# Kernel tuning notes

Hardware: AMD Instinct MI355X
Metric: run time of the kernel (lower is better)

## Reference

```python
"""Hybrid chunk-causal streaming-encoder trunk.

DEPTH layers, each one pre-RMSNorm mixer sub-layer with a residual add. The
normalised input goes through ONE combined input projection whose columns are
partitioned among three parallel branches:
  A) forgetting attention (FoX): softmax attention with a data-dependent
     cumulative log-forget-gate bias, per-frame causal, no rotary;
  B) Mamba-2 SSD: grouped B/C, causal depthwise conv on x|B|C, chunked scan,
     D skip, gated grouped RMSNorm with SiLU(z);
  C) differential attention: (softmax1 - lambda * softmax2) V with learned
     lambda, per-head RMSNorm, partial rotary (first quarter of head dims),
     block-causal chunk mask.
A and C carry their own SiLU gate path (Mamba-block widening); B uses its z.
Each branch is projected to D_MODEL, the three are merged by per-channel
sigmoid gates computed from the normalised input, then one output projection.
A final RMSNorm follows the last layer.

Input  x: (BATCH, SEQ, D_MODEL) float32
Output  : (BATCH, SEQ, D_MODEL)
"""
import math
import jax
import jax.numpy as jnp
from jax import lax
import numpy as np

D_MODEL = 1024
BATCH = 16
SEQ = 2048
DEPTH = 2

CHUNK = 64
Q_BLOCK = 128
N_BRANCH = 3
BRANCH_W = D_MODEL
EPS = 1e-6

FOX_HD = 64
FOX_HEADS = BRANCH_W // FOX_HD

SSM_HD = 64
SSM_HEADS = BRANCH_W // SSM_HD
SSM_W = SSM_HEADS * SSM_HD
SSM_GROUPS = 4
SSM_STATE = 128
SSM_CONV_K = 4
SSM_CONV_DIM = SSM_W + 2 * SSM_GROUPS * SSM_STATE

DIFF_HD = 64
DIFF_HEADS = BRANCH_W // (2 * DIFF_HD)
DIFF_QK_W = DIFF_HEADS * 2 * DIFF_HD
DIFF_V_W = DIFF_HEADS * 2 * DIFF_HD
ROPE_THETA = 500000.0
ROT_DIM = DIFF_HD // 4

SPLIT_SIZES = (
    BRANCH_W, BRANCH_W, BRANCH_W, FOX_HEADS, BRANCH_W,
    SSM_W, SSM_CONV_DIM, SSM_HEADS,
    DIFF_QK_W, DIFF_QK_W, DIFF_V_W, DIFF_V_W,
    N_BRANCH * D_MODEL,
)
N_IN = sum(SPLIT_SIZES)


def rmsnorm(x, w):
    x32 = x.astype(jnp.float32)
    y = x32 * lax.rsqrt(jnp.mean(x32 * x32, axis=-1, keepdims=True) + EPS)
    return (y * w.astype(jnp.float32)).astype(x.dtype)


def partial_rope(x, cos, sin):
    half = ROT_DIM // 2
    x1 = x[..., :half]
    x2 = x[..., half:ROT_DIM]
    rest = x[..., ROT_DIM:]
    rot = jnp.concatenate([x1 * cos - x2 * sin, x2 * cos + x1 * sin], axis=-1)
    return jnp.concatenate([rot.astype(x.dtype), rest], axis=-1)


def causal_depthwise_conv(u, w, b):
    y = lax.conv_general_dilated(
        u, w[:, None, :].astype(u.dtype), window_strides=(1,),
        padding=[(SSM_CONV_K - 1, 0)], dimension_numbers=('NWC', 'WIO', 'NWC'),
        feature_group_count=u.shape[-1])
    return y + b


def forgetting_attention(q, k, v, log_f):
    L = q.shape[2]
    F = jnp.cumsum(log_f, axis=-1)
    scale = q.shape[-1] ** -0.5
    outs = []
    for i in range(L // Q_BLOCK):
        q0, q1 = i * Q_BLOCK, (i + 1) * Q_BLOCK
        s = jnp.einsum('bhqd,bhkd->bhqk', q[:, :, q0:q1], k[:, :, :q1]).astype(jnp.float32) * scale
        s = s + F[:, :, q0:q1, None] - F[:, :, None, :q1]
        tq = jnp.arange(q0, q1)[:, None]
        tk = jnp.arange(q1)[None, :]
        s = jnp.where(tk <= tq, s, -jnp.inf)
        p = jax.nn.softmax(s, axis=-1).astype(v.dtype)
        outs.append(jnp.einsum('bhqk,bhkd->bhqd', p, v[:, :, :q1]))
    return jnp.concatenate(outs, axis=2)


def differential_attention(q, k, v, lam):
    L = q.shape[3]
    scale = q.shape[-1] ** -0.5
    outs = []
    for i in range(L // Q_BLOCK):
        q0, q1 = i * Q_BLOCK, (i + 1) * Q_BLOCK
        s = jnp.einsum('bhcqd,bhckd->bhcqk', q[:, :, :, q0:q1], k[:, :, :, :q1]).astype(jnp.float32) * scale
        cq = (jnp.arange(q0, q1) // CHUNK)[:, None]
        ck = (jnp.arange(q1) // CHUNK)[None, :]
        s = jnp.where(ck <= cq, s, -jnp.inf)
        p = jax.nn.softmax(s, axis=-1)
        a = (p[:, :, 0] - lam * p[:, :, 1]).astype(v.dtype)
        outs.append(jnp.einsum('bhqk,bhkd->bhqd', a, v[:, :, :q1]))
    return jnp.concatenate(outs, axis=2)


def ssd_scan(x, dt, a, b, c):
    bsz, L, H, P = x.shape
    G, N = b.shape[-2], b.shape[-1]
    nc = L // CHUNK
    hg = H // G
    x = x.reshape(bsz, nc, CHUNK, G, hg, P)
    dt = dt.reshape(bsz, nc, CHUNK, G, hg)
    b = b.reshape(bsz, nc, CHUNK, G, N)
    c = c.reshape(bsz, nc, CHUNK, G, N)
    xdt = x * dt[..., None].astype(x.dtype)
    a_cs = jnp.cumsum(dt * a.reshape(G, hg), axis=2)
    seg = a_cs[:, :, :, None] - a_cs[:, :, None, :]
    tril = jnp.tril(jnp.ones((CHUNK, CHUNK), dtype=bool))[:, :, None, None]
    decay = jnp.exp(jnp.where(tril, seg, -jnp.inf))
    cb = jnp.einsum('bclgn,bcsgn->bclsg', c, b)
    y_diag = jnp.einsum('bclsg,bclsgh,bcsghp->bclghp', cb, decay, xdt)
    decay_states = jnp.exp(a_cs[:, :, -1:] - a_cs)
    states = jnp.einsum('bcsgn,bcsgh,bcsghp->bcghpn', b, decay_states, xdt)
    chunk_decay = jnp.exp(a_cs[:, :, -1])

    def step(h, inp):
        st, dec = inp
        h_new = h * dec[..., None, None] + st
        return h_new, h

    init = jnp.zeros((bsz, G, hg, P, N), dtype=states.dtype)
    _, prev = lax.scan(step, init, (states.swapaxes(0, 1), chunk_decay.swapaxes(0, 1)))
    prev = prev.swapaxes(0, 1)
    y_off = jnp.einsum('bclgn,bcghpn,bclgh->bclghp', c, prev, jnp.exp(a_cs))
    return (y_diag + y_off).reshape(bsz, L, H, P)


def hybrid_layer(x, layer, norm_w, w_in, b_forget, conv_w, conv_b, dt_bias, a_log,
                 d_skip, ssm_norm_w, diff_lambda, subln_w, w_branch, w_out, cos, sin):
    bsz, L, _ = x.shape
    h = rmsnorm(x, norm_w)
    proj = jnp.einsum('bld,de->ble', h, w_in)
    split_points = np.cumsum(SPLIT_SIZES)[:-1].tolist()
    (fq, fk, fv, ff, fg, sz, sxbc, sdt, dq, dk, dv, dg, mg) = jnp.split(proj, split_points, axis=-1)

    def heads(t, n, d):
        return t.reshape(bsz, L, n, d).transpose(0, 2, 1, 3)
    log_f = jax.nn.log_sigmoid((ff + b_forget).astype(jnp.float32)).transpose(0, 2, 1)
    o_a = forgetting_attention(heads(fq, FOX_HEADS, FOX_HD), heads(fk, FOX_HEADS, FOX_HD),
                               heads(fv, FOX_HEADS, FOX_HD), log_f)
    y_a = o_a.transpose(0, 2, 1, 3).reshape(bsz, L, BRANCH_W) * jax.nn.silu(fg)

    xbc = jax.nn.silu(causal_depthwise_conv(sxbc, conv_w, conv_b))
    gn = SSM_GROUPS * SSM_STATE
    xs, bs, cs = jnp.split(xbc, [SSM_W, SSM_W + gn], axis=-1)
    dt = jax.nn.softplus((sdt + dt_bias).astype(jnp.float32))
    a = -jnp.exp(a_log.astype(jnp.float32))
    xh = xs.reshape(bsz, L, SSM_HEADS, SSM_HD)
    y = ssd_scan(xh, dt, a, bs.reshape(bsz, L, SSM_GROUPS, SSM_STATE),
                 cs.reshape(bsz, L, SSM_GROUPS, SSM_STATE))
    y = (y + xh * d_skip[:, None]).reshape(bsz, L, SSM_W)
    yg = (y * jax.nn.silu(sz)).reshape(bsz, L, SSM_GROUPS, SSM_W // SSM_GROUPS)
    y_b = rmsnorm(yg, jnp.ones((SSM_W // SSM_GROUPS,), jnp.float32)).reshape(bsz, L, SSM_W) * ssm_norm_w

    q = partial_rope(dq.reshape(bsz, L, DIFF_HEADS, 2, DIFF_HD), cos, sin).transpose(0, 2, 3, 1, 4)
    k = partial_rope(dk.reshape(bsz, L, DIFF_HEADS, 2, DIFF_HD), cos, sin).transpose(0, 2, 3, 1, 4)
    v = heads(dv, DIFF_HEADS, 2 * DIFF_HD)
    lam_init = 0.8 - 0.6 * math.exp(-0.3 * layer)
    lp = diff_lambda.astype(jnp.float32)
    lam = jnp.exp(jnp.sum(lp[0] * lp[1])) - jnp.exp(jnp.sum(lp[2] * lp[3])) + lam_init
    o_c = differential_attention(q, k, v, lam)
    o_c = rmsnorm(o_c, subln_w) * (1.0 - lam_init)
    y_c = o_c.transpose(0, 2, 1, 3).reshape(bsz, L, DIFF_V_W) * jax.nn.silu(dg)

    gates = jax.nn.sigmoid(mg).reshape(bsz, L, N_BRANCH, D_MODEL)
    branches = jnp.stack([y_a, y_b, y_c], axis=2)
    proj_br = jnp.einsum('blnw,nwd->blnd', branches, w_branch)
    merged = jnp.sum(gates * proj_br, axis=2)
    return x + jnp.einsum('bld,de->ble', merged, w_out)


def setup_inputs(seed: int = 0) -> dict:
    key = jax.random.key(seed)
    ks = jax.random.split(key, 16)
    f32 = jnp.float32
    x = jax.random.normal(ks[0], (BATCH, SEQ, D_MODEL), f32)
    norm_w = 1.0 + 0.02 * jax.random.normal(ks[1], (DEPTH, D_MODEL), f32)
    w_in = jax.random.normal(ks[2], (DEPTH, D_MODEL, N_IN), f32) * D_MODEL ** -0.5
    b_forget = jax.random.uniform(ks[3], (DEPTH, FOX_HEADS), f32, minval=1.0, maxval=4.0)
    conv_w = jax.random.normal(ks[4], (DEPTH, SSM_CONV_K, SSM_CONV_DIM), f32) * SSM_CONV_K ** -0.5
    conv_b = 0.01 * jax.random.normal(ks[5], (DEPTH, SSM_CONV_DIM), f32)
    dt0 = jnp.exp(jax.random.uniform(ks[6], (DEPTH, SSM_HEADS), f32,
                                     minval=math.log(1e-3), maxval=math.log(1e-1)))
    dt_bias = dt0 + jnp.log(-jnp.expm1(-dt0))
    a_log = jnp.log(jax.random.uniform(ks[7], (DEPTH, SSM_HEADS), f32, minval=1.0, maxval=16.0))
    d_skip = 1.0 + 0.02 * jax.random.normal(ks[8], (DEPTH, SSM_HEADS), f32)
    ssm_norm_w = 1.0 + 0.02 * jax.random.normal(ks[9], (DEPTH, SSM_W), f32)
    diff_lambda = 0.1 * jax.random.normal(ks[10], (DEPTH, 4, DIFF_HD), f32)
    subln_w = 1.0 + 0.02 * jax.random.normal(ks[11], (DEPTH, 2 * DIFF_HD), f32)
    w_branch = jax.random.normal(ks[12], (DEPTH, N_BRANCH, BRANCH_W, D_MODEL), f32) * BRANCH_W ** -0.5
    w_out = jax.random.normal(ks[13], (DEPTH, D_MODEL, D_MODEL), f32) * D_MODEL ** -0.5
    final_norm_w = 1.0 + 0.02 * jax.random.normal(ks[14], (D_MODEL,), f32)
    return {'x': x, 'norm_w': norm_w, 'w_in': w_in, 'b_forget': b_forget, 'conv_w': conv_w,
            'conv_b': conv_b, 'dt_bias': dt_bias, 'a_log': a_log, 'd_skip': d_skip,
            'ssm_norm_w': ssm_norm_w, 'diff_lambda': diff_lambda, 'subln_w': subln_w,
            'w_branch': w_branch, 'w_out': w_out, 'final_norm_w': final_norm_w}


def reference(x, norm_w, w_in, b_forget, conv_w, conv_b, dt_bias, a_log, d_skip,
              ssm_norm_w, diff_lambda, subln_w, w_branch, w_out, final_norm_w):
    L = x.shape[1]
    pos = jnp.arange(L, dtype=jnp.float32)
    inv_freq = ROPE_THETA ** (-jnp.arange(0, ROT_DIM, 2, dtype=jnp.float32) / ROT_DIM)
    ang = pos[:, None] * inv_freq[None, :]
    cos = jnp.cos(ang)[:, None, None, :]
    sin = jnp.sin(ang)[:, None, None, :]
    for layer in range(DEPTH):
        x = hybrid_layer(x, layer, norm_w[layer], w_in[layer], b_forget[layer], conv_w[layer],
                         conv_b[layer], dt_bias[layer], a_log[layer], d_skip[layer],
                         ssm_norm_w[layer], diff_lambda[layer], subln_w[layer],
                         w_branch[layer], w_out[layer], cos, sin)
    return rmsnorm(x, final_norm_w)
```

## Files before the change

### kernel.hip

```cpp
#include <hip/hip_runtime.h>
#include <hip/hip_cooperative_groups.h>
#include <cstdio>
#include <cstdint>
#include <cstddef>
#include <cmath>
namespace cg = cooperative_groups;
namespace pg8 {
#define PG8_LAS __attribute__((address_space(3)))
typedef unsigned short bf16_t;
typedef short bf16x8 __attribute__((ext_vector_type(8)));
typedef float f32x4 __attribute__((ext_vector_type(4)));
typedef unsigned u32x4 __attribute__((ext_vector_type(4)));
constexpr int BM = 256, BK = 64, HALF = 128, HTB = HALF * BK * 2  , STAGE_BYTES = 8 * HTB, NXCD = 8, WGM = 8;

__host__ __device__ __forceinline__ int lds_byte(int r, int c) { const int st = (r >> 4) * 2 + (c >> 5), rr = r & 15, cc = c & 31, ob = rr * 64 + cc * 2; return st * 1024 + (ob ^ (((ob >> 9) & 1) << 5)); }
__host__ __device__ __forceinline__ void stage_rc(int b, int& R, int& C) { const int st = b / 1024, sb = b % 1024, swz = sb ^ (((sb >> 9) & 1) << 5); R = (st >> 1) * 16 + swz / 64; C = (st & 1) * 32 + (swz % 64) / 2; }
__host__ __device__ __forceinline__ int perm32(int rho) { const int n = rho >> 4, i = rho & 15; return 8 * (i >> 2) + 4 * n + (i & 3); }

struct Unit { int pm, pn; };
struct Gemm { const bf16_t* A; const bf16_t* Bt; int M, N, K, lda; };

struct StaticOrder {
    int nM, nN, nwg, G, c;
    __host__ __device__ void init(int M, int N, int G_, int c_) { nM = M / BM; nN = N / BM; nwg = nM * nN; G = G_; c = c_; }
// ... 196 lines not shown
#pragma unroll
                for (int m = 0; m < 4; ++m)
#pragma unroll
                    for (int n = 0; n < 2; ++n) acc[a][b][m][n] = (f32x4){0.f, 0.f, 0.f, 0.f};
        cur = nxt; cA = nA; cB = nB; ++ui;
        if constexpr (ALIGN_EPI) { if (wr == 1) PG8_BAR; }
    }
    PG8_WAIT_V(0);
    if constexpr (!ALIGN_EPI) { if (wr == 0) PG8_BAR; }
    PG8_BAR;
    if constexpr (Epi::AFTER_DRAIN) { E.fused(acc, cur, wr, wc, fr, fq, lds, wid, lane); S.done(cur); }
#undef PG8_SA
#undef PG8_SB
#undef PG8_STAGE
#undef PG8_LDA
#undef PG8_LDB
#undef PG8_MMA
#undef PG8_WAIT_V
#undef PG8_WAIT_L
#undef PG8_BAR
#undef PG8_SCHED
}
}

#define LAS __attribute__((address_space(3)))
typedef unsigned short bf16_t;
typedef short bf16x8 __attribute__((ext_vector_type(8)));
typedef short v4i16_t __attribute__((ext_vector_type(4)));
typedef float f32x4 __attribute__((ext_vector_type(4)));
typedef float f32x16 __attribute__((ext_vector_type(16)));
typedef unsigned u32x4 __attribute__((ext_vector_type(4)));
typedef unsigned u32x2 __attribute__((ext_vector_type(2)));
typedef float f32x2 __attribute__((ext_vector_type(2)));

constexpr int DM = 1024, SEQ = 2048, NBATCH = 16, MT = NBATCH * SEQ;
constexpr int GB = 4, TG = GB * SEQ, NGRP = NBATCH / GB;
constexpr int LDP = pg8::LDP, NP = 14592, NIN = 14368;
constexpr int C_FQ = 0, C_FK = 1024, C_FV = 2048, C_FG = 3072, C_SZ = 4096, C_XBC = 5120, C_DQ = 7168, C_DK = 8192, C_DV = 9216, C_DG = 10240, C_MG = 11264;
constexpr float EPS = 1e-6f, LOG2E = 1.4426950408889634f, C2 = 0.125f * 1.4426950408889634f;
constexpr int NTHR = 512, NWAVES = 8;
constexpr int LDS_BYTES = 147456, LDS_MISC = 131072 + 8192;

constexpr size_t WS_CTR = 0, WS_BAR = 32768, WS_ROPE = 65536, WS_LAM = WS_ROPE + 131072, WS_WIN = 1u << 20;
constexpr size_t WS_WBR = WS_WIN + (size_t)2 * NP * 1024 * 2;
constexpr size_t WS_WOUT = WS_WBR + (size_t)6 * 1024 * 1024 * 2;
constexpr size_t WS_H = WS_WOUT + (size_t)2 * 1024 * 1024 * 2;
constexpr size_t WS_PROJ = WS_H + (size_t)MT * 1024 * 2;
constexpr size_t WS_SMALL = WS_PROJ + (size_t)TG * LDP * 2;
constexpr size_t WS_F2 = WS_SMALL + (size_t)TG * 32 * 4;
constexpr size_t WS_CD = WS_F2 + (size_t)GB * 16 * SEQ * 4;
constexpr size_t WS_M32 = WS_CD + 65536;
constexpr size_t WS_M16 = WS_M32 + (size_t)TG * 1024 * 4;
constexpr size_t WS_ST = WS_M16 + (size_t)TG * 1024 * 2;
constexpr size_t WS_END = WS_ST + (size_t)GB * 32 * 16 * 8192 * 4;

struct Args { const float* in[15]; float* out; unsigned char* ws; };

__device__ __forceinline__ unsigned f2bf(float f) { unsigned u = __builtin_bit_cast(unsigned, f); return (u + 0x7fffu + ((u >> 16) & 1u)) >> 16; }
__device__ __forceinline__ unsigned pk2(float lo, float hi) { return pg8::cvt_pk_bf16(lo, hi); }
__device__ __forceinline__ float bflo(unsigned w) { return __uint_as_float(w << 16); }
__device__ __forceinline__ float bfhi(unsigned w) { return __uint_as_float(w & 0xffff0000u); }
__device__ __forceinline__ float bf1(bf16_t b) { return __uint_as_float(((unsigned)b) << 16); }
__device__ __forceinline__ float lx_xor(float v, int mask, int lane) { return __int_as_float(__builtin_amdgcn_ds_bpermute((lane ^ mask) << 2, __float_as_int(v))); }
__device__ __forceinline__ float lx_up(float v, int d, int lane) { return __int_as_float(__builtin_amdgcn_ds_bpermute((lane - d) << 2, __float_as_int(v))); }
__device__ __forceinline__ float wave_sum(float v, int lane) {
#pragma unroll
    for (int o = 1; o < 64; o <<= 1) v += lx_xor(v, o, lane);
    return v;
}
__device__ __forceinline__ int crow(int r, int hi) { return (r & 3) + 8 * (r >> 2) + 4 * hi; }
#define LDS_WAIT() asm volatile("s_waitcnt lgkmcnt(0)" ::: "memory")
#define THREAD_IDS() int lane; asm volatile("v_mbcnt_lo_u32_b32 %0, -1, 0\n\tv_mbcnt_hi_u32_b32 %0, -1, %0" : "=v"(lane)); int wave = w0; asm volatile("" : "+s"(wave)); const int tid = wave * 64 + lane; (void)tid
#define MFMA32(a, b, c) __builtin_amdgcn_mfma_f32_32x32x16_bf16((a), (b), (c), 0, 0, 0)
#define MFMA16(a, b, c) __builtin_amdgcn_mfma_f32_16x16x32_bf16((a), (b), (c), 0, 0, 0)

__device__ __forceinline__ int lbx() { int b = (int)blockIdx.x; asm volatile("" : "+s"(b)); return b; }
__device__ __forceinline__ unsigned char* wsl(unsigned char* p) { asm volatile("" : "+s"(p)); return p; }
__device__ __forceinline__ int next_unit(unsigned* ctr, unsigned char* lds, int w0) {
    volatile int* slot = (volatile int*)(lds + LDS_MISC);
    __syncthreads();
    if (w0 == 0) { int lane; asm volatile("v_mbcnt_lo_u32_b32 %0, -1, 0\n\tv_mbcnt_hi_u32_b32 %0, -1, %0" : "=v"(lane)); if (lane == 0) *slot = (int)atomicAdd(ctr, 1u); }
    __syncthreads();
    return *slot;
}

__device__ __forceinline__ int win_src_col(int n) {
    if (n < 3072) return n;
    if (n < 7168) return n + 16;
    if (n < 14336) return n + 32;
    if (n < 14352) return 3072 + (n - 14336);
    if (n < 14368) return 7184 + (n - 14352);
    return -1;
}
template <bool MAP> __device__ __forceinline__ void transpose_item(const float* W, int K, int Nsrc, bf16_t* WT, float* scr, int kb, int nb, int lane) {
    const int k0 = 64 * kb, n0 = 32 * nb;
    const int nn = n0 + (lane & 31); const int src = MAP ? win_src_col(nn) : nn;
#pragma unroll 8
    for (int i = 0; i < 32; ++i) { const int kk = 2 * i + (lane >> 5); scr[kk * 33 + (lane & 31)] = (src >= 0) ? W[(size_t)(k0 + kk) * Nsrc + src] : 0.f; }
    LDS_WAIT();
    const int c = lane & 7;
#pragma unroll
    for (int j = 0; j < 4; ++j) { const int n = (lane >> 3) + 8 * j; const float* s = scr + (8 * c) * 33 + n;
        u32x4 o; o.x = pk2(s[0 * 33], s[1 * 33]); o.y = pk2(s[2 * 33], s[3 * 33]); o.z = pk2(s[4 * 33], s[5 * 33]); o.w = pk2(s[6 * 33], s[7 * 33]);
        *(u32x4*)(WT + (size_t)(n0 + n) * K + k0 + 8 * c) = o; }
    LDS_WAIT();
}
__device__ __forceinline__ void p0_prologue(const Args& a, unsigned char* lds, int w0) {
    THREAD_IDS();
    unsigned char* ws = wsl(a.ws);
    float* scr = (float*)(lds + wave * 8448);
    const int gw = blockIdx.x * NWAVES + wave, NGW = gridDim.x * NWAVES;
    constexpr int I_IN = 16 * (NP / 32), I_SQ = 16 * 32;
    constexpr int NITEMS = 2 * I_IN + 8 * I_SQ;
    for (int it = gw; it < NITEMS; it += NGW) {
        int r = it;
        if (r < 2 * I_IN) { const int layer = r / I_IN; r -= layer * I_IN;
            transpose_item<true>(a.in[2] + (size_t)layer * 1024 * NIN, 1024, NIN, (bf16_t*)(ws + WS_WIN) + (size_t)layer * NP * 1024, scr, r / (NP / 32), r % (NP / 32), lane); continue; }
        r -= 2 * I_IN;
        if (r < 6 * I_SQ) { const int mi = r / I_SQ; r -= mi * I_SQ;
            transpose_item<false>(a.in[12] + (size_t)mi * 1024 * 1024, 1024, 1024, (bf16_t*)(ws + WS_WBR) + (size_t)mi * 1024 * 1024, scr, r / 32, r % 32, lane); continue; }
        r -= 6 * I_SQ;
        { const int mi = r / I_SQ; r -= mi * I_SQ;
            transpose_item<false>(a.in[13] + (size_t)mi * 1024 * 1024, 1024, 1024, (bf16_t*)(ws + WS_WOUT) + (size_t)mi * 1024 * 1024, scr, r / 32, r % 32, lane); }
    }
    for (int idx = blockIdx.x * NTHR + tid; idx < SEQ * 8; idx += gridDim.x * NTHR) {
        const int pos = idx >> 3, i = idx & 7;
        const float inv = powf(500000.0f, -(float)(2 * i) / 16.0f);
        const float ang = (float)pos * inv;
        ((f32x2*)(ws + WS_ROPE))[idx] = (f32x2){cosf(ang), sinf(ang)};
    }
    if (blockIdx.x == 0) {
        if (tid < 64) ((unsigned*)(ws + WS_CTR))[tid * 64] = 0u;
        if (tid >= 128 && tid < 192) { const int k = tid - 128, layer = k >> 5, c = k & 31;
            ((float*)(ws + WS_LAM))[16 + k] = (c < 16) ? a.in[3][layer * 16 + c] : a.in[6][layer * 16 + c - 16]; }
        if (tid >= 64 && tid < 66) { const int layer = tid - 64; const float* lp = a.in[10] + layer * 256;
            float s1 = 0.f, s2 = 0.f;
            for (int d = 0; d < 64; ++d) { s1 += lp[d] * lp[64 + d]; s2 += lp[128 + d] * lp[192 + d]; }
// ... 56 lines not shown
__device__ __forceinline__ void put_T(unsigned char* img, int chrow0, int s0, const float (&v)[8][8]) {
#pragma unroll
    for (int ch = 0; ch < 8; ++ch) { u32x4 o; o.x = pk2(v[0][ch], v[1][ch]); o.y = pk2(v[2][ch], v[3][ch]); o.z = pk2(v[4][ch], v[5][ch]); o.w = pk2(v[6][ch], v[7][ch]);
        *(u32x4*)(img + (chrow0 + ch) * XTP + s0 * 2) = o; }
}
__device__ __forceinline__ void put_N(unsigned char* img, int n0, int s0, const float (&v)[8][8]) {
#pragma unroll
    for (int p = 0; p < 8; ++p) { u32x4 o; o.x = pk2(v[p][0], v[p][1]); o.y = pk2(v[p][2], v[p][3]); o.z = pk2(v[p][4], v[p][5]); o.w = pk2(v[p][6], v[p][7]);
        *(u32x4*)(img + (s0 + p) * BNP + n0 * 2) = o; }
}

__device__ __forceinline__ void ssd_states_unit(const Args& a, int layer, int u, unsigned char* lds, int w0) {
    THREAD_IDS();
    const int g = u & 3, c = (u >> 2) & 31, bl = u >> 7;
    unsigned char* ws = wsl(a.ws);
    const bf16_t* PROJ = (const bf16_t*)(ws + WS_PROJ);
    const size_t row0 = (size_t)bl * SEQ + c * 64;
    ssd_acs(lds, (const float*)(ws + WS_SMALL), row0, g, a.in[7] + layer * 16, wave, lane);
    __syncthreads();
    const float* ACS = (const float*)(lds + SL_ACS); const float* DTL = (const float*)(lds + SL_DT);
    const int cgi = tid & 63, pg = tid >> 6;
    if (cgi < 48) {
        const int chx = (cgi < 32) ? (g * 256 + cgi * 8) : (1024 + g * 128 + (cgi - 32) * 8);
        float v[8][8];
        conv8x8(v, PROJ + row0 * LDP + C_XBC + chx, pg, c, a.in[4] + (size_t)layer * 4 * 2048 + chx, a.in[5] + layer * 2048 + chx);
        if (cgi < 32) { const int hh = cgi >> 3; const float al = ACS[hh * 64 + 63];
#pragma unroll
            for (int p = 0; p < 8; ++p) { const int s = pg * 8 + p; const float sc = __expf(al - ACS[hh * 64 + s]) * DTL[hh * 64 + s];
#pragma unroll
                for (int ch = 0; ch < 8; ++ch) v[p][ch] *= sc; }
            put_T(lds + SL_XT, cgi * 8, pg * 8, v);
        } else put_T(lds + SL_B, (cgi - 32) * 8, pg * 8, v);
    }
    __syncthreads();
    const int fr = lane & 15, fq = lane >> 4, hh = wave >> 1, nh = wave & 1;
    f32x4 acc[4][4];
#pragma unroll
    for (int i = 0; i < 4; ++i)
#pragma unroll
        for (int j = 0; j < 4; ++j) acc[i][j] = (f32x4){0.f, 0.f, 0.f, 0.f};
#pragma unroll
    for (int ks = 0; ks < 2; ++ks) {
        bf16x8 af[4], bf[4];
#pragma unroll
        for (int i = 0; i < 4; ++i) af[i] = *(const bf16x8*)(lds + SL_B + (64 * nh + 16 * i + fr) * XTP + (32 * ks + 8 * fq) * 2);
#pragma unroll
        for (int j = 0; j < 4; ++j) bf[j] = *(const bf16x8*)(lds + SL_XT + (hh * 64 + 16 * j + fr) * XTP + (32 * ks + 8 * fq) * 2);
#pragma unroll
        for (int i = 0; i < 4; ++i)
#pragma unroll
            for (int j = 0; j < 4; ++j) acc[i][j] = MFMA16(af[i], bf[j], acc[i][j]);
    }
    const int h = 4 * g + hh;
    float* ST = (float*)(ws + WS_ST) + ((size_t)(bl * 32 + c) * 16 + h) * 8192;
#pragma unroll
    for (int i = 0; i < 4; ++i)
#pragma unroll
        for (int j = 0; j < 4; ++j) *(f32x4*)(ST + (16 * j + fr) * 128 + 64 * nh + 16 * i + 4 * fq) = acc[i][j];
    if (tid < 4) ((float*)(ws + WS_CD))[(bl * 32 + c) * 16 + 4 * g + tid] = __expf(ACS[tid * 64 + 63]);
}

__device__ __forceinline__ void ssd_scan_unit(const Args& a, int u, int w0) {
    THREAD_IDS();
    const int qt = u & 3, h = (u >> 2) & 15, bl = u >> 6;
    float* ST = (float*)(wsl(a.ws) + WS_ST); const float* CD = (const float*)(wsl(a.ws) + WS_CD);
    const int e = qt * 2048 + tid * 4;
    float z0 = 0.f; asm volatile("" : "+v"(z0));
    f32x4 hc = (f32x4){z0, z0, z0, z0};
#pragma unroll 1
    for (int c0 = 0; c0 < 32; c0 += 16) {
        f32x4 sv[16];
#pragma unroll
        for (int c = 0; c < 16; ++c) sv[c] = *(const f32x4*)(ST + ((size_t)(bl * 32 + c0 + c) * 16 + h) * 8192 + e);
#pragma unroll
        for (int c = 0; c < 16; ++c) { const float dec = CD[(bl * 32 + c0 + c) * 16 + h];
            *(f32x4*)(ST + ((size_t)(bl * 32 + c0 + c) * 16 + h) * 8192 + e) = hc; hc = hc * dec + sv[c]; }
    }
}

__device__ __forceinline__ void ssd_out_unit(const Args& a, int layer, int u, unsigned char* lds, int w0, bool dry = false) {
    THREAD_IDS();
    const int g = u & 3, c = (u >> 2) & 31, bl = u >> 7;
    unsigned char* ws = wsl(a.ws);
    bf16_t* PROJ = (bf16_t*)(ws + WS_PROJ);
    const size_t row0 = (size_t)bl * SEQ + c * 64;
    ssd_acs(lds, (const float*)(ws + WS_SMALL), row0, g, a.in[7] + layer * 16, wave, lane);
    const int cgi = tid & 63, pg = tid >> 6;
    {
        const int chx = (cgi < 32) ? (g * 256 + cgi * 8) : (cgi < 48) ? (1024 + g * 128 + (cgi - 32) * 8) : (1536 + g * 128 + (cgi - 48) * 8);
        float v[8][8];
        conv8x8(v, PROJ + row0 * LDP + C_XBC + chx, pg, c, a.in[4] + (size_t)layer * 4 * 2048 + chx, a.in[5] + layer * 2048 + chx);
        if (cgi < 32) put_T(lds + SL_XT, cgi * 8, pg * 8, v);
        else if (cgi < 48) put_N(lds + SL_B, (cgi - 32) * 8, pg * 8, v);
        else put_N(lds + SL_C, (cgi - 48) * 8, pg * 8, v);
    }
    __syncthreads();
    const float* ACS = (const float*)(lds + SL_ACS); const float* DTL = (const float*)(lds + SL_DT);
    const int fr = lane & 15, fq = lane >> 4, hh = wave >> 1, lh = wave & 1, h = 4 * g + hh;
    const float* PV = (const float*)(ws + WS_ST) + ((size_t)(bl * 32 + c) * 16 + h) * 8192;
    f32x4 acc[4][2], dd[4][2];
#pragma unroll
    for (int i = 0; i < 4; ++i)
#pragma unroll
        for (int j = 0; j < 2; ++j) { acc[i][j] = (f32x4){0.f, 0.f, 0.f, 0.f}; dd[i][j] = (f32x4){0.f, 0.f, 0.f, 0.f}; }
#pragma unroll
    for (int ks = 0; ks < 4; ++ks) {
        bf16x8 cf[2];
#pragma unroll
        for (int lt = 0; lt < 2; ++lt) cf[lt] = *(const bf16x8*)(lds + SL_C + (32 * lh + 16 * lt + fr) * BNP + (32 * ks + 8 * fq) * 2);
#pragma unroll
        for (int pt = 0; pt < 4; ++pt) { const float* pp = PV + (16 * pt + fr) * 128 + 32 * ks + 8 * fq;
            const f32x4 x0 = *(const f32x4*)pp, x1 = *(const f32x4*)(pp + 4);
            u32x4 w; w.x = pk2(x0.x, x0.y); w.y = pk2(x0.z, x0.w); w.z = pk2(x1.x, x1.y); w.w = pk2(x1.z, x1.w);
            const bf16x8 af = __builtin_bit_cast(bf16x8, w);
#pragma unroll
            for (int lt = 0; lt < 2; ++lt) acc[pt][lt] = MFMA16(af, cf[lt], acc[pt][lt]); }
#pragma unroll
        for (int st = 0; st < 4; ++st) if (st < 2 || lh) { const bf16x8 bfv = *(const bf16x8*)(lds + SL_B + (16 * st + fr) * BNP + (32 * ks + 8 * fq) * 2);
#pragma unroll
            for (int lt = 0; lt < 2; ++lt) dd[st][lt] = MFMA16(bfv, cf[lt], dd[st][lt]); }
    }
    float acl[2];
#pragma unroll
    for (int lt = 0; lt < 2; ++lt) { acl[lt] = ACS[hh * 64 + 32 * lh + 16 * lt + fr]; const float e = __expf(acl[lt]);
#pragma unroll
        for (int pt = 0; pt < 4; ++pt) acc[pt][lt] *= e; }
#pragma unroll
    for (int st = 0; st < 4; ++st) if (st < 2 || lh) {
#pragma unroll
        for (int r = 0; r < 4; ++r) { const int s = 16 * st + 4 * fq + r; const float as = ACS[hh * 64 + s], ds = DTL[hh * 64 + s];
#pragma unroll
            for (int lt = 0; lt < 2; ++lt) { const int l = 32 * lh + 16 * lt + fr; dd[st][lt][r] = (s <= l) ? dd[st][lt][r] * __expf(acl[lt] - as) * ds : 0.f; } }
    }
#pragma unroll
    for (int kk = 0; kk < 2; ++kk) if (kk == 0 || lh) {
        bf16x8 mb[2];
#pragma unroll
        for (int lt = 0; lt < 2; ++lt) { u32x4 w; w.x = pk2(dd[2 * kk][lt][0], dd[2 * kk][lt][1]); w.y = pk2(dd[2 * kk][lt][2], dd[2 * kk][lt][3]);
            w.z = pk2(dd[2 * kk + 1][lt][0], dd[2 * kk + 1][lt][1]); w.w = pk2(dd[2 * kk + 1][lt][2], dd[2 * kk + 1][lt][3]); mb[lt] = __builtin_bit_cast(bf16x8, w); }
#pragma unroll
        for (int pt = 0; pt < 4; ++pt) { const unsigned char* xr = lds + SL_XT + (hh * 64 + 16 * pt + fr) * XTP + (32 * kk + 4 * fq) * 2;
            const u32x2 lo = *(const u32x2*)xr, hi2 = *(const u32x2*)(xr + 32);
            const bf16x8 af = __builtin_bit_cast(bf16x8, (u32x4){lo.x, lo.y, hi2.x, hi2.y});
#pragma unroll
            for (int lt = 0; lt < 2; ++lt) acc[pt][lt] = MFMA16(af, mb[lt], acc[pt][lt]); }
    }
    const float dsk = a.in[8][layer * 16 + h];
    float ss[2] = {0.f, 0.f};
#pragma unroll
    for (int lt = 0; lt < 2; ++lt) { const int l = 32 * lh + 16 * lt + fr;
#pragma unroll
        for (int pt = 0; pt < 4; ++pt) { const int p4 = 16 * pt + 4 * fq;
            const u32x2 zw = *(const u32x2*)(PROJ + (row0 + l) * LDP + C_SZ + h * 64 + p4);
            const float zz[4] = {bflo(zw.x), bfhi(zw.x), bflo(zw.y), bfhi(zw.y)};
#pragma unroll
            for (int r = 0; r < 4; ++r) { const float xv = bf1(*(const bf16_t*)(lds + SL_XT + (hh * 64 + p4 + r) * XTP + l * 2));
                const float y = (acc[pt][lt][r] + xv * dsk) * zz[r]; acc[pt][lt][r] = y; ss[lt] += y * y; } } }
#pragma unroll
    for (int lt = 0; lt < 2; ++lt) { ss[lt] += lx_xor(ss[lt], 16, lane); ss[lt] += lx_xor(ss[lt], 32, lane);
        if (fq == 0) ((float*)(lds + SL_PART))[hh * 64 + 32 * lh + 16 * lt + fr] = ss[lt]; }
    __syncthreads();
    const float* nw = a.in[9] + layer * 1024 + h * 64;
#pragma unroll
    for (int lt = 0; lt < 2; ++lt) { const int l = 32 * lh + 16 * lt + fr; const float* pr = (const float*)(lds + SL_PART);
        const float tot = (pr[l] + pr[64 + l]) + (pr[128 + l] + pr[192 + l]);
        const float rs = rsqrtf(tot * (1.0f / 256.0f) + EPS);
#pragma unroll
        for (int pt = 0; pt < 4; ++pt) { const int p4 = 16 * pt + 4 * fq; const f32x4 wv = *(const f32x4*)(nw + p4);
            u32x2 o; o.x = pk2(acc[pt][lt][0] * rs * wv.x, acc[pt][lt][1] * rs * wv.y); o.y = pk2(acc[pt][lt][2] * rs * wv.z, acc[pt][lt][3] * rs * wv.w);
            if (dry) *(u32x2*)((bf16_t*)(ws + WS_M16) + (row0 + l) * 1024 + h * 64 + p4) = o; else *(u32x2*)(PROJ + (row0 + l) * LDP + C_SZ + h * 64 + p4) = o; } }
}

__device__ __forceinline__ void fcum_unit(const Args& a, int fu, int w0) {
// ... 258 lines not shown
            __builtin_amdgcn_fence(__ATOMIC_ACQUIRE, "agent");
            xb_add(&bar[XB_XGEN(b.x)], 1u);
            asm volatile("s_waitcnt vmcnt(0)" ::: "memory");
        } else {
            XB_SPIN(xb_ld(&bar[XB_XGEN(b.x)]) == gen, bar);
            __builtin_amdgcn_fence(__ATOMIC_ACQUIRE, "agent");
            asm volatile("s_waitcnt vmcnt(0)" ::: "memory");
        }
    }
    __syncthreads();
}

__global__ void __launch_bounds__(NTHR, 2) hybrid_fwd(Args args) {
    extern __shared__ __attribute__((aligned(16))) unsigned char lds[];
    cg::grid_group grid = cg::this_grid();
    const int wave0 = __builtin_amdgcn_readfirstlane((int)threadIdx.x >> 6);
#define ws (wsl(args.ws))
#define CTR ((unsigned*)(ws + WS_CTR))
    LAS unsigned char* ldsl = (LAS unsigned char*)lds;

#ifndef PHM
#define PHM 0xffff
#endif
    { volatile LAS unsigned* st0 = (volatile LAS unsigned*)(ldsl + LDS_MISC + 64); if (threadIdx.x < 2) st0[threadIdx.x] = 0u; }
    if (blockIdx.x == 0) { unsigned* bw = (unsigned*)(ws + WS_BAR); for (int i = threadIdx.x; i < XCD_BAR_WORDS; i += NTHR) bw[i] = 0u; }
    __syncthreads();
    p0_prologue(args, lds, wave0);
    grid.sync();
    const XcdBarrier xbar = xcd_barrier_post((unsigned*)(ws + WS_BAR), (volatile LAS unsigned*)(ldsl + LDS_MISC + 64));
#define GRID_SYNC() xcd_barrier(xbar, wave0)
    for (int layer = 0; layer < 2; ++layer) {
        const float* xin = (layer == 0) ? args.in[0] : args.out;
        if (PHM & 2) norm_rows<true>(xin, args.in[1] + layer * 1024, (bf16_t*)(ws + WS_H), nullptr, wave0);
        GRID_SYNC();
        for (int g = 0; g < NGRP; ++g) {
            const int pass = layer * NGRP + g;
            if (PHM & 4) { pg8::Gemm gm{(const bf16_t*)(ws + WS_H) + (size_t)g * TG * 1024, (const bf16_t*)(ws + WS_WIN) + (size_t)layer * NP * 1024, TG, NP, 1024, 1024};
              pg8::StaticOrder S; S.init(TG, NP, (int)gridDim.x, lbx());
              pg8::EpiProj E{(bf16_t*)(ws + WS_PROJ), (float*)(ws + WS_SMALL), (const float*)(ws + WS_LAM) + 16 + layer * 32};
              pg8::gemm_phase<pg8::EpiProj, pg8::StaticOrder, true, true>(ldsl, gm, S, E, wave0); }
            if (g > 0 && lbx() >= 128) {
              pg8::Gemm gm{(const bf16_t*)(ws + WS_M16), (const bf16_t*)(ws + WS_WOUT) + (size_t)layer * 1024 * 1024, TG, 1024, 1024, 1024};
              pg8::StaticOrder S; S.init(TG, 1024, (int)gridDim.x, lbx() - 128);
              pg8::EpiRes E{xin + (size_t)(g - 1) * TG * 1024, args.out + (size_t)(g - 1) * TG * 1024};
              pg8::gemm_phase<pg8::EpiRes, pg8::StaticOrder, true, true>(ldsl, gm, S, E, wave0); }
            GRID_SYNC();
#ifndef EXPER
#define EXPER 0
#endif
            if (EXPER == 2) { pg8::Gemm gm{(const bf16_t*)(ws + WS_H) + (size_t)g * TG * 1024, (const bf16_t*)(ws + WS_WIN) + (size_t)layer * NP * 1024, TG, NP, 1024, 1024};
              pg8::StaticOrder S; S.init(TG, NP, (int)gridDim.x, lbx());
              pg8::EpiProj E{(bf16_t*)(ws + WS_PROJ), (float*)(ws + WS_SMALL), (const float*)(ws + WS_LAM) + 16 + layer * 32};
              pg8::gemm_phase<pg8::EpiProj, pg8::StaticOrder, true, true>(ldsl, gm, S, E, wave0); GRID_SYNC(); }
            if (EXPER == 3) { unsigned* ctr = CTR + (24 + pass) * 64;
              for (;;) { const int u = next_unit(ctr, lds, wave0); if (u >= 512) break; ssd_states_unit(args, layer, u, lds, wave0); } GRID_SYNC(); }
            if (EXPER == 5) { for (int q = 0; q < 10; ++q) GRID_SYNC(); }
            { unsigned* ctr = CTR + (pass * 3 + 0) * 64;
              for (;;) { const int u = next_unit(ctr, lds, wave0); if (u >= 648) break;
                  if (u < 8) fcum_unit(args, u, wave0);
                  else if (u < 136) rope_unit(args, u - 8, wave0);
                  else ssd_states_unit(args, layer, u - 136, lds, wave0); } }
            GRID_SYNC();
            if (EXPER == 1) { unsigned* ctr = CTR + (24 + pass) * 64;
              for (;;) { const int u = next_unit(ctr, lds, wave0); if (u >= 768) break;
                  if (u < 256) diff_unit(args, layer, u & 31, 7 - (u >> 5), lds, wave0, true);
                  else { const int j = u - 256; fox_unit(args, j & 63, 7 - (j >> 6), lds, wave0, true); } } GRID_SYNC(); }
            { unsigned* ctr = CTR + (pass * 3 + 1) * 64;
              for (;;) { const int u = next_unit(ctr, lds, wave0); if (u >= 1024) break;
                  if (u < 256) ssd_scan_unit(args, u, wave0);
                  else if (u < 512) { const int j = u - 256; diff_unit(args, layer, j & 31, 7 - (j >> 5), lds, wave0); }
                  else { const int j = u - 512; fox_unit(args, j & 63, 7 - (j >> 6), lds, wave0); } } }
            GRID_SYNC();
            if (EXPER == 3) { unsigned* ctr = CTR + (32 + pass) * 64;
              for (;;) { const int u = next_unit(ctr, lds, wave0); if (u >= 512) break; ssd_out_unit(args, layer, u, lds, wave0, true); } GRID_SYNC(); }
            { const int n = (lbx() < 128) ? 0 : 2;
              const int ycol = (n == 0) ? C_FQ : C_DQ;
              pg8::Gemm gm{(const bf16_t*)(ws + WS_PROJ) + ycol, (const bf16_t*)(ws + WS_WBR) + (size_t)(layer * 3 + n) * 1024 * 1024, TG, 1024, 1024, LDP};
              pg8::StaticOrder S; S.init(TG, 1024, (int)gridDim.x, lbx() & 127);
              pg8::EpiGate E{(const bf16_t*)(ws + WS_PROJ) + C_MG + n * 1024, (float*)(ws + WS_M32), (bf16_t*)(ws + WS_M16), n};
              pg8::gemm_phase<pg8::EpiGate, pg8::StaticOrder, true, true>(ldsl, gm, S, E, wave0); }
            { unsigned* ctr = CTR + (pass * 3 + 2) * 64;
              for (;;) { const int u = next_unit(ctr, lds, wave0); if (u >= 512) break; ssd_out_unit(args, layer, u, lds, wave0); } }
            GRID_SYNC();
            { pg8::Gemm gm{(const bf16_t*)(ws + WS_PROJ) + C_SZ, (const bf16_t*)(ws + WS_WBR) + (size_t)(layer * 3 + 1) * 1024 * 1024, TG, 1024, 1024, LDP};
              pg8::StaticOrder S; S.init(TG, 1024, (int)gridDim.x, lbx());
              pg8::EpiGate E{(const bf16_t*)(ws + WS_PROJ) + C_MG + 1024, (float*)(ws + WS_M32), (bf16_t*)(ws + WS_M16), 1};
              pg8::gemm_phase<pg8::EpiGate, pg8::StaticOrder, true, true>(ldsl, gm, S, E, wave0); }
            GRID_SYNC();
        }
        { pg8::Gemm gm{(const bf16_t*)(ws + WS_M16), (const bf16_t*)(ws + WS_WOUT) + (size_t)layer * 1024 * 1024, TG, 1024, 1024, 1024};
          pg8::StaticOrder S; S.init(TG, 1024, (int)gridDim.x, lbx());
          pg8::EpiRes E{xin + (size_t)(NGRP - 1) * TG * 1024, args.out + (size_t)(NGRP - 1) * TG * 1024};
          pg8::gemm_phase<pg8::EpiRes, pg8::StaticOrder, true, true>(ldsl, gm, S, E, wave0); }
        GRID_SYNC();
    }
#undef ws
#undef CTR
    if (PHM & 4096) norm_rows<false>(args.out, args.in[14], nullptr, args.out, wave0);
}

extern "C" void kernel_launch(void* const* d_in, const int* in_sizes, int n_in, void* d_out, int out_size, void* d_ws, size_t ws_size, hipStream_t stream) {
    static int grid = 0;
    if (grid == 0) {
        if (n_in != 15 || out_size != MT * DM || ws_size < WS_END) { fprintf(stderr, "kernel_launch: unexpected shapes (n_in %d out %d ws %zu need %zu)\n", n_in, out_size, ws_size, (size_t)WS_END); grid = -1; return; }
        int dev = 0, cus = 0, per_cu = 0;
        hipGetDevice(&dev); hipDeviceGetAttribute(&cus, hipDeviceAttributeMultiprocessorCount, dev);
        if (hipFuncSetAttribute((const void*)hybrid_fwd, hipFuncAttributeMaxDynamicSharedMemorySize, LDS_BYTES) != hipSuccess) { fprintf(stderr, "kernel_launch: hipFuncSetAttribute failed\n"); grid = -1; return; }
        if (hipOccupancyMaxActiveBlocksPerMultiprocessor(&per_cu, (const void*)hybrid_fwd, NTHR, LDS_BYTES) != hipSuccess || per_cu < 1) { fprintf(stderr, "kernel_launch: occupancy query gave %d\n", per_cu); per_cu = 1; }
        (void)hipGetLastError();
        grid = cus * 1;
    }
    if (grid < 0) return;
    Args a{};
    for (int i = 0; i < 15; ++i) a.in[i] = (const float*)d_in[i];
    a.out = (float*)d_out; a.ws = (unsigned char*)d_ws;
    void* kargs[] = {&a};
    hipError_t e = hipLaunchCooperativeKernel((const void*)hybrid_fwd, dim3(grid), dim3(NTHR), kargs, LDS_BYTES, stream);
    if (e != hipSuccess) fprintf(stderr, "kernel_launch: cooperative launch failed: %s (grid %d)\n", hipGetErrorString(e), grid);
}
```

Baseline: 6.057 ms.

## Store SSD chunk states in bf16 and prefetch previous states before MFMA

SSD per-chunk states are now written in bf16 instead of fp32. The scan reads the bf16 states and writes the running prefix states to a separate bf16 buffer, so ssd_out no longer converts fp32 to bf16 on load. In ssd_out the previous-state fragments are loaded before the LDS barrier, and the C/B fragments are hoisted into register arrays with sched barriers to batch the MFMAs. The unit-claim atomic is also split into draw and publish steps behind a macro, and the dead experiment branches are removed. This roughly halves state traffic but adds bf16 rounding to the accumulated state input and raises register pressure.

```diff
diff --git a/kernel.hip b/kernel.hip
--- a/kernel.hip
+++ b/kernel.hip
@@ -272,12 +272,15 @@
 constexpr size_t WS_M32 = WS_CD + 65536;
 constexpr size_t WS_M16 = WS_M32 + (size_t)TG * 1024 * 4;
 constexpr size_t WS_ST = WS_M16 + (size_t)TG * 1024 * 2;
+constexpr size_t WS_PREV = WS_ST + (size_t)GB * 32 * 16 * 8192 * 2;
 constexpr size_t WS_END = WS_ST + (size_t)GB * 32 * 16 * 8192 * 4;
 
 struct Args { const float* in[15]; float* out; unsigned char* ws; };
 
 __device__ __forceinline__ unsigned f2bf(float f) { unsigned u = __builtin_bit_cast(unsigned, f); return (u + 0x7fffu + ((u >> 16) & 1u)) >> 16; }
 __device__ __forceinline__ unsigned pk2(float lo, float hi) { return pg8::cvt_pk_bf16(lo, hi); }
+typedef __bf16 bf16x2_t __attribute__((ext_vector_type(2)));
+__device__ __forceinline__ unsigned pk2m(float lo, float hi) { const f32x2 v = {lo, hi}; return __builtin_bit_cast(unsigned, __builtin_convertvector(v, bf16x2_t)); }
 __device__ __forceinline__ float bflo(unsigned w) { return __uint_as_float(w << 16); }
 __device__ __forceinline__ float bfhi(unsigned w) { return __uint_as_float(w & 0xffff0000u); }
 __device__ __forceinline__ float bf1(bf16_t b) { return __uint_as_float(((unsigned)b) << 16); }
@@ -296,13 +299,16 @@
 
 __device__ __forceinline__ int lbx() { int b = (int)blockIdx.x; asm volatile("" : "+s"(b)); return b; }
 __device__ __forceinline__ unsigned char* wsl(unsigned char* p) { asm volatile("" : "+s"(p)); return p; }
-__device__ __forceinline__ int next_unit(unsigned* ctr, unsigned char* lds, int w0) {
+__device__ __forceinline__ int q_draw(unsigned* ctr, int w0) { int v = 0; if (w0 == 0) { int lane; asm volatile("v_mbcnt_lo_u32_b32 %0, -1, 0\n\tv_mbcnt_hi_u32_b32 %0, -1, %0" : "=v"(lane)); if (lane == 0) v = (int)atomicAdd(ctr, 1u); } return v; }
+__device__ __forceinline__ int q_pub(int drawn, unsigned char* lds, int w0) {
     volatile int* slot = (volatile int*)(lds + LDS_MISC);
     __syncthreads();
-    if (w0 == 0) { int lane; asm volatile("v_mbcnt_lo_u32_b32 %0, -1, 0\n\tv_mbcnt_hi_u32_b32 %0, -1, %0" : "=v"(lane)); if (lane == 0) *slot = (int)atomicAdd(ctr, 1u); }
+    if (w0 == 0) { int lane; asm volatile("v_mbcnt_lo_u32_b32 %0, -1, 0\n\tv_mbcnt_hi_u32_b32 %0, -1, %0" : "=v"(lane)); if (lane == 0) *slot = drawn; }
     __syncthreads();
     return *slot;
 }
+#define UNIT_LOOP(ctr_, total_, body_) do { unsigned* c__ = (ctr_); \
+    for (;;) { const int d__ = q_draw(c__, wave0); const int u = q_pub(d__, lds, wave0); if (u >= (total_)) break; body_ } } while (0)
 
 __device__ __forceinline__ int win_src_col(int n) {
     if (n < 3072) return n;
@@ -465,29 +471,32 @@
             for (int j = 0; j < 4; ++j) acc[i][j] = MFMA16(af[i], bf[j], acc[i][j]);
     }
     const int h = 4 * g + hh;
-    float* ST = (float*)(ws + WS_ST) + ((size_t)(bl * 32 + c) * 16 + h) * 8192;
+    bf16_t* ST = (bf16_t*)(ws + WS_ST) + ((size_t)(bl * 32 + c) * 16 + h) * 8192;
 #pragma unroll
     for (int i = 0; i < 4; ++i)
 #pragma unroll
-        for (int j = 0; j < 4; ++j) *(f32x4*)(ST + (16 * j + fr) * 128 + 64 * nh + 16 * i + 4 * fq) = acc[i][j];
+        for (int j = 0; j < 4; ++j) { u32x2 w; w.x = pk2m(acc[i][j][0], acc[i][j][1]); w.y = pk2m(acc[i][j][2], acc[i][j][3]);
+            *(u32x2*)(ST + (16 * j + fr) * 128 + 64 * nh + 16 * i + 4 * fq) = w; }
     if (tid < 4) ((float*)(ws + WS_CD))[(bl * 32 + c) * 16 + 4 * g + tid] = __expf(ACS[tid * 64 + 63]);
 }
 
 __device__ __forceinline__ void ssd_scan_unit(const Args& a, int u, int w0) {
     THREAD_IDS();
     const int qt = u & 3, h = (u >> 2) & 15, bl = u >> 6;
-    float* ST = (float*)(wsl(a.ws) + WS_ST); const float* CD = (const float*)(wsl(a.ws) + WS_CD);
+    const bf16_t* ST = (const bf16_t*)(wsl(a.ws) + WS_ST); bf16_t* PV = (bf16_t*)(wsl(a.ws) + WS_PREV); const float* CD = (const float*)(wsl(a.ws) + WS_CD);
     const int e = qt * 2048 + tid * 4;
     float z0 = 0.f; asm volatile("" : "+v"(z0));
     f32x4 hc = (f32x4){z0, z0, z0, z0};
 #pragma unroll 1
     for (int c0 = 0; c0 < 32; c0 += 16) {
-        f32x4 sv[16];
-#pragma unroll
-        for (int c = 0; c < 16; ++c) sv[c] = *(const f32x4*)(ST + ((size_t)(bl * 32 + c0 + c) * 16 + h) * 8192 + e);
+        u32x2 sv[16];
+#pragma unroll
+        for (int c = 0; c < 16; ++c) sv[c] = *(const u32x2*)(ST + ((size_t)(bl * 32 + c0 + c) * 16 + h) * 8192 + e);
 #pragma unroll
         for (int c = 0; c < 16; ++c) { const float dec = CD[(bl * 32 + c0 + c) * 16 + h];
-            *(f32x4*)(ST + ((size_t)(bl * 32 + c0 + c) * 16 + h) * 8192 + e) = hc; hc = hc * dec + sv[c]; }
+            u32x2 w; w.x = pk2(hc[0], hc[1]); w.y = pk2(hc[2], hc[3]);
+            *(u32x2*)(PV + ((size_t)(bl * 32 + c0 + c) * 16 + h) * 8192 + e) = w;
+            hc = hc * dec + (f32x4){bflo(sv[c].x), bfhi(sv[c].x), bflo(sv[c].y), bfhi(sv[c].y)}; }
     }
 }
 
@@ -507,31 +516,45 @@
         else if (cgi < 48) put_N(lds + SL_B, (cgi - 32) * 8, pg * 8, v);
         else put_N(lds + SL_C, (cgi - 48) * 8, pg * 8, v);
     }
+    const int fr = lane & 15, fq = lane >> 4, hh = wave >> 1, lh = wave & 1, h = 4 * g + hh;
+    const bf16_t* PV = (const bf16_t*)(ws + WS_PREV) + ((size_t)(bl * 32 + c) * 16 + h) * 8192;
+    bf16x8 pa[4][4];
+#pragma unroll
+    for (int ks = 0; ks < 4; ++ks)
+#pragma unroll
+        for (int pt = 0; pt < 4; ++pt) pa[ks][pt] = *(const bf16x8*)(PV + (16 * pt + fr) * 128 + 32 * ks + 8 * fq);
     __syncthreads();
     const float* ACS = (const float*)(lds + SL_ACS); const float* DTL = (const float*)(lds + SL_DT);
-    const int fr = lane & 15, fq = lane >> 4, hh = wave >> 1, lh = wave & 1, h = 4 * g + hh;
-    const float* PV = (const float*)(ws + WS_ST) + ((size_t)(bl * 32 + c) * 16 + h) * 8192;
     f32x4 acc[4][2], dd[4][2];
 #pragma unroll
     for (int i = 0; i < 4; ++i)
 #pragma unroll
         for (int j = 0; j < 2; ++j) { acc[i][j] = (f32x4){0.f, 0.f, 0.f, 0.f}; dd[i][j] = (f32x4){0.f, 0.f, 0.f, 0.f}; }
-#pragma unroll
-    for (int ks = 0; ks < 4; ++ks) {
-        bf16x8 cf[2];
-#pragma unroll
-        for (int lt = 0; lt < 2; ++lt) cf[lt] = *(const bf16x8*)(lds + SL_C + (32 * lh + 16 * lt + fr) * BNP + (32 * ks + 8 * fq) * 2);
-#pragma unroll
-        for (int pt = 0; pt < 4; ++pt) { const float* pp = PV + (16 * pt + fr) * 128 + 32 * ks + 8 * fq;
-            const f32x4 x0 = *(const f32x4*)pp, x1 = *(const f32x4*)(pp + 4);
-            u32x4 w; w.x = pk2(x0.x, x0.y); w.y = pk2(x0.z, x0.w); w.z = pk2(x1.x, x1.y); w.w = pk2(x1.z, x1.w);
-            const bf16x8 af = __builtin_bit_cast(bf16x8, w);
-#pragma unroll
-            for (int lt = 0; lt < 2; ++lt) acc[pt][lt] = MFMA16(af, cf[lt], acc[pt][lt]); }
-#pragma unroll
-        for (int st = 0; st < 4; ++st) if (st < 2 || lh) { const bf16x8 bfv = *(const bf16x8*)(lds + SL_B + (16 * st + fr) * BNP + (32 * ks + 8 * fq) * 2);
-#pragma unroll
-            for (int lt = 0; lt < 2; ++lt) dd[st][lt] = MFMA16(bfv, cf[lt], dd[st][lt]); }
+    bf16x8 cf[4][2];
+#pragma unroll
+    for (int ks = 0; ks < 4; ++ks)
+#pragma unroll
+        for (int lt = 0; lt < 2; ++lt) cf[ks][lt] = *(const bf16x8*)(lds + SL_C + (32 * lh + 16 * lt + fr) * BNP + (32 * ks + 8 * fq) * 2);
+    __builtin_amdgcn_sched_barrier(0);
+#pragma unroll
+    for (int ks = 0; ks < 4; ++ks)
+#pragma unroll
+        for (int pt = 0; pt < 4; ++pt)
+#pragma unroll
+            for (int lt = 0; lt < 2; ++lt) acc[pt][lt] = MFMA16(pa[ks][pt], cf[ks][lt], acc[pt][lt]);
+    __builtin_amdgcn_sched_barrier(0);
+    {   bf16x8 bq[4][4];
+#pragma unroll
+        for (int ks = 0; ks < 4; ++ks)
+#pragma unroll
+            for (int st = 0; st < 4; ++st) if (st < 2 || lh) bq[ks][st] = *(const bf16x8*)(lds + SL_B + (16 * st + fr) * BNP + (32 * ks + 8 * fq) * 2);
+        __builtin_amdgcn_sched_barrier(0);
+#pragma unroll
+        for (int ks = 0; ks < 4; ++ks)
+#pragma unroll
+            for (int st = 0; st < 4; ++st) if (st < 2 || lh) {
+#pragma unroll
+                for (int lt = 0; lt < 2; ++lt) dd[st][lt] = MFMA16(bq[ks][st], cf[ks][lt], dd[st][lt]); }
     }
     float acl[2];
 #pragma unroll
@@ -896,35 +919,24 @@
               pg8::StaticOrder S; S.init(TG, NP, (int)gridDim.x, lbx());
               pg8::EpiProj E{(bf16_t*)(ws + WS_PROJ), (float*)(ws + WS_SMALL), (const float*)(ws + WS_LAM) + 16 + layer * 32};
               pg8::gemm_phase<pg8::EpiProj, pg8::StaticOrder, true, true>(ldsl, gm, S, E, wave0); GRID_SYNC(); }
-            if (EXPER == 3) { unsigned* ctr = CTR + (24 + pass) * 64;
-              for (;;) { const int u = next_unit(ctr, lds, wave0); if (u >= 512) break; ssd_states_unit(args, layer, u, lds, wave0); } GRID_SYNC(); }
             if (EXPER == 5) { for (int q = 0; q < 10; ++q) GRID_SYNC(); }
-            { unsigned* ctr = CTR + (pass * 3 + 0) * 64;
-              for (;;) { const int u = next_unit(ctr, lds, wave0); if (u >= 648) break;
+            UNIT_LOOP(CTR + (pass * 3 + 0) * 64, 648,
                   if (u < 8) fcum_unit(args, u, wave0);
                   else if (u < 136) rope_unit(args, u - 8, wave0);
-                  else ssd_states_unit(args, layer, u - 136, lds, wave0); } }
+                  else ssd_states_unit(args, layer, u - 136, lds, wave0););
             GRID_SYNC();
-            if (EXPER == 1) { unsigned* ctr = CTR + (24 + pass) * 64;
-              for (;;) { const int u = next_unit(ctr, lds, wave0); if (u >= 768) break;
-                  if (u < 256) diff_unit(args, layer, u & 31, 7 - (u >> 5), lds, wave0, true);
-                  else { const int j = u - 256; fox_unit(args, j & 63, 7 - (j >> 6), lds, wave0, true); } } GRID_SYNC(); }
-            { unsigned* ctr = CTR + (pass * 3 + 1) * 64;
-              for (;;) { const int u = next_unit(ctr, lds, wave0); if (u >= 1024) break;
+            UNIT_LOOP(CTR + (pass * 3 + 1) * 64, 1024,
                   if (u < 256) ssd_scan_unit(args, u, wave0);
                   else if (u < 512) { const int j = u - 256; diff_unit(args, layer, j & 31, 7 - (j >> 5), lds, wave0); }
-                  else { const int j = u - 512; fox_unit(args, j & 63, 7 - (j >> 6), lds, wave0); } } }
+                  else { const int j = u - 512; fox_unit(args, j & 63, 7 - (j >> 6), lds, wave0); });
             GRID_SYNC();
-            if (EXPER == 3) { unsigned* ctr = CTR + (32 + pass) * 64;
-              for (;;) { const int u = next_unit(ctr, lds, wave0); if (u >= 512) break; ssd_out_unit(args, layer, u, lds, wave0, true); } GRID_SYNC(); }
             { const int n = (lbx() < 128) ? 0 : 2;
               const int ycol = (n == 0) ? C_FQ : C_DQ;
               pg8::Gemm gm{(const bf16_t*)(ws + WS_PROJ) + ycol, (const bf16_t*)(ws + WS_WBR) + (size_t)(layer * 3 + n) * 1024 * 1024, TG, 1024, 1024, LDP};
               pg8::StaticOrder S; S.init(TG, 1024, (int)gridDim.x, lbx() & 127);
               pg8::EpiGate E{(const bf16_t*)(ws + WS_PROJ) + C_MG + n * 1024, (float*)(ws + WS_M32), (bf16_t*)(ws + WS_M16), n};
               pg8::gemm_phase<pg8::EpiGate, pg8::StaticOrder, true, true>(ldsl, gm, S, E, wave0); }
-            { unsigned* ctr = CTR + (pass * 3 + 2) * 64;
-              for (;;) { const int u = next_unit(ctr, lds, wave0); if (u >= 512) break; ssd_out_unit(args, layer, u, lds, wave0); } }
+            UNIT_LOOP(CTR + (pass * 3 + 2) * 64, 512, ssd_out_unit(args, layer, u, lds, wave0););
             GRID_SYNC();
             { pg8::Gemm gm{(const bf16_t*)(ws + WS_PROJ) + C_SZ, (const bf16_t*)(ws + WS_WBR) + (size_t)(layer * 3 + 1) * 1024 * 1024, TG, 1024, 1024, LDP};
               pg8::StaticOrder S; S.init(TG, 1024, (int)gridDim.x, lbx());
```

New measurement: 5.850 ms. 1.04x faster.
